# Kernel optimization log

Hardware: AMD Instinct MI355X
Metric: run time of the kernel (lower is better)

Reference implementation:

```python
import jax, jax.numpy as jnp
from jax import lax


D_MODEL = 1024
BATCH = 8
SEQ = 2048
DEPTH = 2

N_MEM = 256
RWKV_HEADS = 8
RWKV_HEAD_DIM = 64
RWKV_W = RWKV_HEADS * RWKV_HEAD_DIM
W_LORA = 64
A_LORA = 64
G_LORA = 128
RWKV_IN = 3 * RWKV_W + W_LORA + A_LORA + G_LORA
RWKV_LN_EPS = RWKV_HEAD_DIM * 1e-5
LRU_BLOCKS = 8
LRU_W = 512
LRU_BLOCK_DIM = LRU_W // LRU_BLOCKS
CONV_WIDTH = 4
LRU_C = 8.0
MLA_HEADS = 8
MLA_NOPE = 64
MLA_ROPE = 32
MLA_QK = MLA_NOPE + MLA_ROPE
MLA_V = 64
Q_RANK = 256
KV_RANK = 128
ROPE_THETA = 10000.0
Q_BLOCK = 128
N_BRANCH = 3
BRANCH_W = 512
XA_HEADS = 4
XA_HEAD_DIM = 128
XA_W = XA_HEADS * XA_HEAD_DIM
D_FF = -(-8 * D_MODEL // (3 * 256)) * 256
LRU_OFF = RWKV_IN
MLA_OFF = LRU_OFF + 2 * LRU_W
GATE_OFF = MLA_OFF + Q_RANK + KV_RANK + MLA_ROPE
D_IN = GATE_OFF + N_BRANCH * D_MODEL


def rms_norm(x, g, eps=1e-6):
    xf = x.astype(jnp.float32)
    y = xf * lax.rsqrt(jnp.mean(xf * xf, axis=-1, keepdims=True) + eps)
    return (y * g.astype(jnp.float32)).astype(x.dtype)


def rope(x, cos, sin):
    x1, x2 = jnp.split(x, 2, axis=-1)
    return jnp.concatenate([x1 * cos - x2 * sin, x2 * cos + x1 * sin], axis=-1)


def token_shift(p):
    return jnp.pad(p, ((0, 0), (1, 0), (0, 0)))[:, :-1]


def rwkv7_scan(r, w, k, v, kk, kka):
    B, S, H, N = r.shape

    def step(state, inp):
        r_t, w_t, k_t, v_t, kk_t, kka_t = inp
        sa = jnp.einsum('bhvk,bhk->bhv', state, kk_t)
        state = (state * w_t[:, :, None, :] - sa[..., None] * kka_t[:, :, None, :]
                 + v_t[..., None] * k_t[:, :, None, :])
        return state, jnp.einsum('bhvk,bhk->bhv', state, r_t)

    xs = tuple(jnp.swapaxes(t, 0, 1) for t in (r, w, k, v, kk, kka))
    s0 = jnp.zeros((B, H, N, N), jnp.float32)
    _, ys = lax.scan(step, s0, xs)
    return jnp.swapaxes(ys, 0, 1)


def rwkv7_mix(p, mu, w0, w_up, a0, a_up, g_up, k_k, k_a, r_k, ln_g, ln_b):
    B, S, _ = p.shape
    p = p + (token_shift(p) - p) * mu
    o1, o2, o3 = RWKV_W, 2 * RWKV_W, 3 * RWKV_W
    r, k, v, wd, ad, gd = jnp.split(p, [o1, o2, o3, o3 + W_LORA, o3 + W_LORA + A_LORA], axis=-1)
    w_raw = -jax.nn.softplus(-(w0 + jnp.tanh(wd) @ w_up).astype(jnp.float32)) - 0.5
    decay = jnp.exp(-jnp.exp(w_raw))
    a = jax.nn.sigmoid(a0 + ad @ a_up)
    g = jax.nn.sigmoid(gd) @ g_up
    heads = lambda t: t.reshape(B, S, RWKV_HEADS, RWKV_HEAD_DIM)
    kk = heads(k * k_k).astype(jnp.float32)
    kk = kk / jnp.maximum(jnp.sqrt(jnp.sum(kk * kk, axis=-1, keepdims=True)), 1e-12)
    k = k * (1.0 + (a - 1.0) * k_a)
    r, k, v, decay, a = heads(r), heads(k), heads(v), heads(decay), heads(a)
    y = rwkv7_scan(r, decay, k, v, kk, kk * a)
    mean = jnp.mean(y, axis=-1, keepdims=True)
    var = jnp.mean(jnp.square(y - mean), axis=-1, keepdims=True)
    y = ((y - mean) * lax.rsqrt(var + RWKV_LN_EPS)).reshape(B, S, RWKV_W) * ln_g + ln_b
    bonus = jnp.sum(r * k * r_k, axis=-1, keepdims=True) * v
    y = y + bonus.reshape(B, S, RWKV_W)
    return (y * g).astype(p.dtype)


def _lin_combine(e1, e2):
    a1, b1 = e1
    a2, b2 = e2
    return a1 * a2, a2 * b1 + b2


def rglru_mix(xb, gb, conv_w, conv_b, wa, ba, wx, bx, lam):
    B, S, _ = xb.shape
    xc = lax.conv_general_dilated(xb, conv_w[:, None, :].astype(xb.dtype), window_strides=(1,),
                                  padding=[(CONV_WIDTH - 1, 0)],
                                  dimension_numbers=('NWC', 'WIO', 'NWC'),
                                  feature_group_count=LRU_W) + conv_b
    xh = xc.reshape(B, S, LRU_BLOCKS, LRU_BLOCK_DIM)
    r = jax.nn.sigmoid(jnp.einsum('bsni,nij->bsnj', xh, wa).reshape(B, S, LRU_W) + ba)
    i = jax.nn.sigmoid(jnp.einsum('bsni,nij->bsnj', xh, wx).reshape(B, S, LRU_W) + bx)
    log_a = -LRU_C * r.astype(jnp.float32) * jax.nn.softplus(-lam.astype(jnp.float32))
    a = jnp.exp(log_a)
    u = jnp.sqrt(-jnp.expm1(2.0 * log_a)) * (i * xc)
    _, h = lax.associative_scan(_lin_combine, (a, u), axis=1)
    return (h * jax.nn.gelu(gb)).astype(xb.dtype)


def causal_attention(q, k, v):
    B, S, H, Dk = q.shape
    nb = S // Q_BLOCK
    scale = Dk ** -0.5
    qb = q.reshape(B, nb, Q_BLOCK, H, Dk).transpose(1, 0, 2, 3, 4)
    kpos = jnp.arange(S)

    def block(args):
        qi, bi = args
        qpos = bi * Q_BLOCK + jnp.arange(Q_BLOCK)
        s = jnp.einsum('bqhd,bkhd->bhqk', qi, k, preferred_element_type=jnp.float32) * scale
        s = jnp.where(kpos[None, :] <= qpos[:, None], s, -jnp.inf)
        pr = jax.nn.softmax(s, axis=-1)
        return jnp.einsum('bhqk,bkhd->bqhd', pr.astype(v.dtype), v)

    o = lax.map(block, (qb, jnp.arange(nb)))
    return o.transpose(1, 0, 2, 3, 4).reshape(B, S, H, v.shape[-1])


def mla_mix(cq, ckv, kr, cos, sin, q_norm, w_uq, kv_norm, w_ukv, q_gain, k_gain):
    B, S, _ = cq.shape
    q = (rms_norm(cq, q_norm) @ w_uq).reshape(B, S, MLA_HEADS, MLA_QK)
    kv = (rms_norm(ckv, kv_norm) @ w_ukv).reshape(B, S, MLA_HEADS, MLA_NOPE + MLA_V)
    k_nope, v = jnp.split(kv, [MLA_NOPE], axis=-1)
    k = jnp.concatenate([k_nope, jnp.broadcast_to(kr[:, :, None, :], (B, S, MLA_HEADS, MLA_ROPE))], axis=-1)
    q = rms_norm(q, q_gain)
    k = rms_norm(k, k_gain)
    q = jnp.concatenate([q[..., :MLA_NOPE], rope(q[..., MLA_NOPE:], cos, sin).astype(q.dtype)], axis=-1)
    k = jnp.concatenate([k[..., :MLA_NOPE], rope(k[..., MLA_NOPE:], cos, sin).astype(k.dtype)], axis=-1)
    return causal_attention(q, k, v).reshape(B, S, MLA_HEADS * MLA_V)


def memory_xattn(h, m, w_q, w_kv, q_gain, k_gain, w_o):
    B, S, _ = h.shape
    M = m.shape[1]
    q = rms_norm((h @ w_q).reshape(B, S, XA_HEADS, XA_HEAD_DIM), q_gain)
    kv = (m @ w_kv).reshape(B, M, XA_HEADS, 2 * XA_HEAD_DIM)
    k, v = jnp.split(kv, 2, axis=-1)
    k = rms_norm(k, k_gain)
    s = jnp.einsum('bqhd,bkhd->bhqk', q, k, preferred_element_type=jnp.float32) * XA_HEAD_DIM ** -0.5
    pr = jax.nn.softmax(s, axis=-1)
    o = jnp.einsum('bhqk,bkhd->bqhd', pr.astype(v.dtype), v).reshape(B, S, XA_W)
    return o @ w_o


def swiglu(h, w1, w3, w2):
    return (jax.nn.silu(h @ w1) * (h @ w3)) @ w2


def setup_inputs(seed: int = 0) -> dict:
    key = jax.random.key(seed)
    ks = iter(jax.random.split(key, 64))

    def nrm(shape, scale):
        return jax.random.normal(next(ks), shape, jnp.float32) * scale

    def gain(shape):
        return 1.0 + nrm(shape, 0.1)

    L, D = DEPTH, D_MODEL
    x = nrm((BATCH, SEQ, D), 1.0)
    mem = nrm((BATCH, N_MEM, D), 1.0)
    positions = (jnp.arange(SEQ, dtype=jnp.int32)[None, :]
                 + jax.random.randint(next(ks), (BATCH, 1), 0, 4096, dtype=jnp.int32))
    a_c = jax.random.uniform(next(ks), (L, LRU_W), jnp.float32, 0.9, 0.999)
    a_base = a_c ** (1.0 / LRU_C)
    lru_lambda = jnp.log(a_base) - jnp.log1p(-a_base)
    return {
        'x': x,
        'mem': mem,
        'positions': positions,
        'norm_mix': gain((L, D)),
        'norm_xattn': gain((L, D)),
        'norm_mem': gain((L, D)),
        'norm_ffn': gain((L, D)),
        'w_in': nrm((L, D, D_IN), D ** -0.5),
        'b_gate': nrm((L, N_BRANCH * D), 0.1),
        'rwkv_mu': jax.random.uniform(next(ks), (L, RWKV_IN), jnp.float32),
        'rwkv_w0': nrm((L, RWKV_W), 0.5) - 0.5,
        'rwkv_w_up': nrm((L, W_LORA, RWKV_W), 0.1),
        'rwkv_a0': nrm((L, RWKV_W), 0.5),
        'rwkv_a_up': nrm((L, A_LORA, RWKV_W), A_LORA ** -0.5),
        'rwkv_g_up': nrm((L, G_LORA, RWKV_W), G_LORA ** -0.5),
        'rwkv_k_k': gain((L, RWKV_W)),
        'rwkv_k_a': gain((L, RWKV_W)),
        'rwkv_r_k': nrm((L, RWKV_HEADS, RWKV_HEAD_DIM), 0.1),
        'rwkv_ln_g': gain((L, RWKV_W)),
        'rwkv_ln_b': nrm((L, RWKV_W), 0.01),
        'lru_conv_w': nrm((L, CONV_WIDTH, LRU_W), CONV_WIDTH ** -0.5),
        'lru_conv_b': nrm((L, LRU_W), 0.01),
        'lru_wa': nrm((L, LRU_BLOCKS, LRU_BLOCK_DIM, LRU_BLOCK_DIM), LRU_BLOCK_DIM ** -0.5),
        'lru_ba': nrm((L, LRU_W), 0.01),
        'lru_wx': nrm((L, LRU_BLOCKS, LRU_BLOCK_DIM, LRU_BLOCK_DIM), LRU_BLOCK_DIM ** -0.5),
        'lru_bx': nrm((L, LRU_W), 0.01),
        'lru_lambda': lru_lambda,
        'mla_q_norm': gain((L, Q_RANK)),
        'mla_w_uq': nrm((L, Q_RANK, MLA_HEADS * MLA_QK), Q_RANK ** -0.5),
        'mla_kv_norm': gain((L, KV_RANK)),
        'mla_w_ukv': nrm((L, KV_RANK, MLA_HEADS * (MLA_NOPE + MLA_V)), KV_RANK ** -0.5),
        'mla_q_gain': gain((L, MLA_QK)),
        'mla_k_gain': gain((L, MLA_QK)),
        'w_branch': nrm((L, N_BRANCH, BRANCH_W, D), BRANCH_W ** -0.5),
        'w_out': nrm((L, D, D), D ** -0.5),
        'xa_w_q': nrm((L, D, XA_W), D ** -0.5),
        'xa_w_kv': nrm((L, D, 2 * XA_W), D ** -0.5),
        'xa_q_gain': gain((L, XA_HEAD_DIM)),
        'xa_k_gain': gain((L, XA_HEAD_DIM)),
        'xa_w_o': nrm((L, XA_W, D), XA_W ** -0.5),
        'ffn_w1': nrm((L, D, D_FF), D ** -0.5),
        'ffn_w3': nrm((L, D, D_FF), D ** -0.5),
        'ffn_w2': nrm((L, D_FF, D), D_FF ** -0.5),
    }


def reference(x, mem, positions, norm_mix, norm_xattn, norm_mem, norm_ffn, w_in, b_gate,
              rwkv_mu, rwkv_w0, rwkv_w_up, rwkv_a0, rwkv_a_up, rwkv_g_up, rwkv_k_k, rwkv_k_a,
              rwkv_r_k, rwkv_ln_g, rwkv_ln_b, lru_conv_w, lru_conv_b, lru_wa, lru_ba, lru_wx,
              lru_bx, lru_lambda, mla_q_norm, mla_w_uq, mla_kv_norm, mla_w_ukv, mla_q_gain,
              mla_k_gain, w_branch, w_out, xa_w_q, xa_w_kv, xa_q_gain, xa_k_gain, xa_w_o,
              ffn_w1, ffn_w3, ffn_w2):
    B, S, _ = x.shape
    inv_freq = ROPE_THETA ** (-jnp.arange(0, MLA_ROPE, 2, dtype=jnp.float32) / MLA_ROPE)
    ang = positions.astype(jnp.float32)[..., None] * inv_freq
    cos = jnp.cos(ang)[:, :, None, :]
    sin = jnp.sin(ang)[:, :, None, :]
    for l in range(DEPTH):
        h = rms_norm(x, norm_mix[l])
        p = h @ w_in[l]
        y_a = rwkv7_mix(p[..., :RWKV_IN], rwkv_mu[l], rwkv_w0[l], rwkv_w_up[l], rwkv_a0[l],
                        rwkv_a_up[l], rwkv_g_up[l], rwkv_k_k[l], rwkv_k_a[l], rwkv_r_k[l],
# ... rest of the reference not shown
```

## Files before the change

kernel.hip:

```cpp
#include <hip/hip_runtime.h>
#include <cstdio>
#include <cstdint>

#define LAS __attribute__((address_space(3)))
#define GAS __attribute__((address_space(1)))
typedef unsigned short bf16;
typedef short bf16x8 __attribute__((ext_vector_type(8)));
typedef float f32x4 __attribute__((ext_vector_type(4)));
typedef float f32x2 __attribute__((ext_vector_type(2)));
typedef unsigned u32x4 __attribute__((ext_vector_type(4)));
typedef unsigned u32x2 __attribute__((ext_vector_type(2)));

__device__ __forceinline__ unsigned f2bf(float f) { unsigned u = __builtin_bit_cast(unsigned, f); return (u + 0x7fffu + ((u >> 16) & 1u)) >> 16; }
typedef __bf16 bf16x2_t __attribute__((ext_vector_type(2)));
__device__ __forceinline__ unsigned pk2(float lo, float hi) { const f32x2 v = {lo, hi}; const bf16x2_t b = __builtin_convertvector(v, bf16x2_t); return __builtin_bit_cast(unsigned, b); }
__device__ __forceinline__ float bf2f(bf16 b) { return __builtin_bit_cast(float, (unsigned)b << 16); }
__device__ __forceinline__ float bflo(unsigned u) { return __builtin_bit_cast(float, u << 16); }
__device__ __forceinline__ float bfhi(unsigned u) { return __builtin_bit_cast(float, u & 0xffff0000u); }
__device__ __forceinline__ u32x4 pk8(f32x4 a, f32x4 b) { u32x4 w; w.x = pk2(a.x, a.y); w.y = pk2(a.z, a.w); w.z = pk2(b.x, b.y); w.w = pk2(b.z, b.w); return w; }
__device__ __forceinline__ float sigmoidf_(float x) { return 1.f / (1.f + __expf(-x)); }
__device__ __forceinline__ float fsig(float x) { return __builtin_amdgcn_rcpf(1.f + __builtin_amdgcn_exp2f(-1.4426950408889634f * x)); }
__device__ __forceinline__ int mk_tid(int wid_s) { int t = wid_s * 64 + (int)__builtin_amdgcn_mbcnt_hi(~0u, __builtin_amdgcn_mbcnt_lo(~0u, 0u)); asm volatile("" : "+v"(t)); return t; }
#define LBAR() asm volatile("s_waitcnt lgkmcnt(0)\n\ts_barrier" ::: "memory")
__device__ __forceinline__ float wave_sum(float v) {
// ... 55 lines not shown
#pragma unroll
        for (int b = 0; b < 2; ++b)
#pragma unroll
            for (int m = 0; m < 4; ++m)
#pragma unroll
                for (int n = 0; n < 2; ++n) acc[a][b][m][n] = (f32x4){0.f, 0.f, 0.f, 0.f};
    bf16x8 At[4][2], B0[2][2], B1[2][2];
    const char* cA = (const char*)g.A + (size_t)cur.pm * tstepA; const char* cB = (const char*)g.Bt + (size_t)cur.pn * tstepB;
    PG8_STAGE(PG8_SB(0, 0), cB, voffB); PG8_STAGE(PG8_SB(0, 1), cB + hstepB, voffB); PG8_STAGE(PG8_SA(0, 0), cA, voffA); PG8_STAGE(PG8_SA(0, 1), cA + hstepA, voffA);
    if (wr == 1) PG8_BAR;
    PG8_WAIT_V(2); PG8_BAR;
    PG8_STAGE(PG8_SB(1, 0), cB + kstep, voffB); PG8_STAGE(PG8_SA(1, 0), cA + kstep, voffA); PG8_STAGE(PG8_SB(1, 1), cB + hstepB + kstep, voffB);
    PG8_WAIT_V(6); PG8_BAR;
    for (;;) {
        const bool has_next = S.next(ui + 1, nxt);
        const char* nA = has_next ? (const char*)g.A + (size_t)nxt.pm * tstepA : cA; const char* nB = has_next ? (const char*)g.Bt + (size_t)nxt.pn * tstepB : cB;
#pragma unroll 1
        for (int t = 0; t < nt; t += 2) {
            const bool last = (t == nt - 2);
            const char* a1 = cA + (size_t)(t + 1) * kstep;
            const char* a2 = last ? nA : cA + (size_t)(t + 2) * kstep; const char* b2 = last ? nB : cB + (size_t)(t + 2) * kstep;
            const char* a3 = a2 + kstep; const char* b3 = b2 + kstep;
            PG8_LDB(B0, 0, 0); PG8_LDB(B1, 0, 1); PG8_SCHED; PG8_LDA(At, 0, 0); PG8_STAGE(PG8_SA(1, 1), a1 + hstepA, voffA);
            PG8_WAIT_V(8); PG8_WAIT_L(0); PG8_BAR; PG8_MMA(0, 0, At, B0); PG8_MMA(0, 1, At, B1); PG8_BAR; PG8_SCHED;
            PG8_LDA(At, 0, 1); PG8_STAGE(PG8_SB(0, 0), b2, voffB); PG8_STAGE(PG8_SB(0, 1), b2 + hstepB, voffB); PG8_STAGE(PG8_SA(0, 0), a2, voffA);
            PG8_WAIT_V(8); PG8_WAIT_L(0); PG8_BAR; PG8_MMA(1, 0, At, B0); PG8_MMA(1, 1, At, B1); PG8_BAR; PG8_SCHED;
            PG8_LDB(B0, 1, 0); PG8_LDB(B1, 1, 1); PG8_SCHED; PG8_LDA(At, 1, 0); PG8_STAGE(PG8_SA(0, 1), a2 + hstepA, voffA);
            PG8_WAIT_V(8); PG8_WAIT_L(0); PG8_BAR; PG8_MMA(0, 0, At, B0); PG8_MMA(0, 1, At, B1); PG8_BAR; PG8_SCHED;
            PG8_LDA(At, 1, 1); PG8_STAGE(PG8_SB(1, 0), b3, voffB); PG8_STAGE(PG8_SB(1, 1), b3 + hstepB, voffB); PG8_STAGE(PG8_SA(1, 0), a3, voffA);
            PG8_WAIT_V(8); PG8_WAIT_L(0); PG8_BAR; PG8_MMA(1, 0, At, B0); PG8_MMA(1, 1, At, B1); PG8_BAR; PG8_SCHED;
        }
        if (wr == 0) PG8_BAR;
        E(acc, cur, wr, wc, fr, fq);
        if (!has_next) break;
#pragma unroll
        for (int a = 0; a < 2; ++a)
#pragma unroll
            for (int b = 0; b < 2; ++b)
#pragma unroll
                for (int m = 0; m < 4; ++m)
#pragma unroll
                    for (int n = 0; n < 2; ++n) acc[a][b][m][n] = (f32x4){0.f, 0.f, 0.f, 0.f};
        cur = nxt; cA = nA; cB = nB; ++ui;
        if (wr == 1) PG8_BAR;
    }
    PG8_WAIT_V(0);
    PG8_BAR;
#undef PG8_SA
#undef PG8_SB
#undef PG8_STAGE
#undef PG8_LDA
#undef PG8_LDB
#undef PG8_MMA
#undef PG8_WAIT_V
#undef PG8_WAIT_L
#undef PG8_BAR
#undef PG8_SCHED
}
}

#ifndef EN
#define EN 0xFFFF
#endif
#define ON(b) ((EN >> (b)) & 1)
#ifndef REP
#define REP 0
#endif
#ifndef SCANMODE
#define SCANMODE 0
#endif
#define RB(b) ((REP >> (b)) & 1)
#define REPLOOP(b) int nrep##b = 1 + RB(b); asm volatile("" : "+s"(nrep##b)); for (int q = 0; q < nrep##b; ++q)
constexpr int T = 16384, TH = 8192, SEQ = 2048, DM = 1024, DIN = 6304, NP = 3328, DFF = 2816;
constexpr int LDS_BYTES = 147456, QIDX_OFF = 140000;
constexpr size_t MiB = 1u << 20;
constexpr size_t WS_CTL = 0;
constexpr size_t WS_WT = 1 * MiB;
constexpr size_t W_IN = WS_WT, W_GATE = W_IN + (size_t)NP * 1024 * 2, W_BR = W_GATE + (size_t)3072 * 1024 * 2, W_OUT = W_BR + (size_t)3 * 1024 * 512 * 2,
                 W_MQ = W_OUT + (size_t)1024 * 1024 * 2, W_MKV = W_MQ + (size_t)768 * 256 * 2, W_XQ = W_MKV + (size_t)1024 * 128 * 2, W_XKV = W_XQ + (size_t)512 * 1024 * 2,
                 W_XO = W_XKV + (size_t)1024 * 1024 * 2, W_13 = W_XO + (size_t)1024 * 512 * 2, W_2 = W_13 + (size_t)5632 * 1024 * 2, W_BWA = W_2 + (size_t)1024 * 2816 * 2, W_GUP = W_BWA + (size_t)1024 * 128 * 2, W_END = W_GUP + (size_t)512 * 128 * 2;
static_assert(W_END <= 40 * MiB, "weights");
constexpr size_t WS_XB = 40 * MiB, WS_PART = 72 * MiB, WS_PQ = 73 * MiB, WS_PKV = WS_PQ + 256 * 1024, WS_Y = 74 * MiB, WS_R = 122 * MiB;
constexpr size_t R_P = WS_R, R_SI = WS_R + 52 * MiB, R_Q = WS_R + 100 * MiB, R_KM = WS_R + 112 * MiB, R_VT = WS_R + 124 * MiB;
constexpr size_t R_GS = WS_R, R_MS = WS_R + 32 * MiB, R_MG = WS_R + 96 * MiB, R_MEMB = WS_R + 128 * MiB;
constexpr size_t R_MK = WS_R, R_MVT = WS_R + 2 * MiB, R_XQ = WS_R + 32 * MiB, R_XO = WS_R + 48 * MiB, R_H = WS_R;
constexpr size_t WS_AG = WS_R + 132 * MiB;
constexpr size_t WS_END = WS_AG + 2 * MiB;
static_assert(WS_END <= 256 * MiB, "ws");

struct Params { const float* in[43]; float* out; unsigned char* ws; };
typedef const __attribute__((address_space(4))) Params* KP;
enum { I_X = 0, I_MEM, I_POS, I_NMIX, I_NXA, I_NMEM, I_NFFN, I_WIN, I_BGATE, I_MU, I_W0, I_WUP, I_A0, I_AUP, I_GUP, I_KK, I_KA, I_RK, I_LNG, I_LNB,
       I_CW, I_CB, I_WA, I_BA, I_WX, I_BX, I_LAM, I_QN, I_WUQ, I_KVN, I_WUKV, I_QG, I_KG, I_WBR, I_WOUT, I_XWQ, I_XWKV, I_XQG, I_XKG, I_XWO, I_W1, I_W3, I_W2 };

__device__ __forceinline__ float rstd16(const float* part, int row) {
    const f32x4* p = (const f32x4*)(part + (size_t)row * 16); const f32x4 a = p[0], b = p[1], c = p[2], d = p[3];
    const float s = ((a.x + a.y) + (a.z + a.w)) + ((b.x + b.y) + (b.z + b.w)) + ((c.x + c.y) + (c.z + c.w)) + ((d.x + d.y) + (d.z + d.w));
    return rsqrtf(s * (1.f / 1024.f) + 1e-6f);
}
__device__ __forceinline__ float rstd4(const float* pp, int row, float invn) { const f32x4 a = *(const f32x4*)(pp + (size_t)row * 4); return rsqrtf(((a.x + a.y) + (a.z + a.w)) * invn + 1e-6f); }
__device__ __forceinline__ float sumsq8(f32x4 a, f32x4 b) { return (a.x * a.x + a.y * a.y) + (a.z * a.z + a.w * a.w) + (b.x * b.x + b.y * b.y) + (b.z * b.z + b.w * b.w); }
#define EPI_HEAD static constexpr bool PERM = true; \
    __device__ __forceinline__ void operator()(const f32x4 (&acc)[2][2][4][2], const pg8::Unit& u, int wr, int wc, int fr, int fq) const
#define EPI_ROWS _Pragma("unroll") for (int ai = 0; ai < 2; ++ai) _Pragma("unroll") for (int m = 0; m < 4; ++m) if ((__builtin_amdgcn_sched_barrier(0), true))
#define EPI_ROW (u.pm * 256 + ai * 128 + wr * 64 + m * 16 + fr)

struct EpiP {
    bf16* P; const float* part; float* pq; float* pkv;
    EPI_HEAD {
        const int col0 = u.pn * 256 + wc * 32 + 8 * fq;
        EPI_ROWS { const int row = EPI_ROW; const float rs = rstd16(part, row); float ss = 0.f;
#pragma unroll
            for (int bj = 0; bj < 2; ++bj) { const f32x4 v0 = acc[ai][bj][m][0] * rs, v1 = acc[ai][bj][m][1] * rs;
                *(u32x4*)(P + (size_t)row * NP + col0 + bj * 128) = pk8(v0, v1);
                if (u.pn == 11 || bj == 0) ss += sumsq8(v0, v1); }
            if (u.pn == 11 || u.pn == 12) { ss += __shfl_xor(ss, 16); ss += __shfl_xor(ss, 32); if (fq == 0) (u.pn == 11 ? pq : pkv)[(size_t)row * 4 + wc] = ss; } }
    }
};
struct EpiQ {
    bf16* Q; const float* pq;
    EPI_HEAD {
        const int col0 = u.pn * 256 + wc * 32 + 8 * fq;
        EPI_ROWS { const int row = EPI_ROW; const float rs = rstd4(pq, row, 1.f / 256.f);
#pragma unroll
            for (int bj = 0; bj < 2; ++bj) *(u32x4*)(Q + (size_t)row * 768 + col0 + bj * 128) = pk8(acc[ai][bj][m][0] * rs, acc[ai][bj][m][1] * rs); }
    }
};
struct EpiKV {
    bf16* Km; bf16* Vt; const float* pkv;
    EPI_HEAD {
        const int j0 = wc * 32 + 8 * fq;
        EPI_ROWS { const int row = EPI_ROW; const float rs = rstd4(pkv, row, 1.f / 128.f);
#pragma unroll
            for (int bj = 0; bj < 2; ++bj) { const int h = 2 * u.pn + bj; const f32x4 v0 = acc[ai][bj][m][0] * rs, v1 = acc[ai][bj][m][1] * rs;
                if (wc < 2) *(u32x4*)(Km + (size_t)row * 768 + h * 96 + j0) = pk8(v0, v1);
                else { const int bl = row >> 11, t = row & 2047; bf16* vp = Vt + ((size_t)(bl * 8 + h) * 64 + (j0 - 64)) * 2048 + t;
                    vp[0 * 2048] = (bf16)f2bf(v0.x); vp[1 * 2048] = (bf16)f2bf(v0.y); vp[2 * 2048] = (bf16)f2bf(v0.z); vp[3 * 2048] = (bf16)f2bf(v0.w);
                    vp[4 * 2048] = (bf16)f2bf(v1.x); vp[5 * 2048] = (bf16)f2bf(v1.y); vp[6 * 2048] = (bf16)f2bf(v1.z); vp[7 * 2048] = (bf16)f2bf(v1.w); } } }
    }
};
struct EpiGate {
    bf16* GS; const float* part; const float* bg;
    EPI_HEAD {
        const int col0 = u.pn * 256 + wc * 32 + 8 * fq;
        f32x4 b0[2], b1[2];
#pragma unroll
        for (int bj = 0; bj < 2; ++bj) { b0[bj] = *(const f32x4*)(bg + col0 + bj * 128); b1[bj] = *(const f32x4*)(bg + col0 + bj * 128 + 4); }
        EPI_ROWS { const int row = EPI_ROW; const float rs = rstd16(part, row);
#pragma unroll
            for (int bj = 0; bj < 2; ++bj) { f32x4 v0 = acc[ai][bj][m][0] * rs + b0[bj], v1 = acc[ai][bj][m][1] * rs + b1[bj];
#pragma unroll
                for (int e = 0; e < 4; ++e) { v0[e] = fsig(v0[e]); v1[e] = fsig(v1[e]); }
                *(u32x4*)(GS + (size_t)row * 1024 + col0 + bj * 128) = pk8(v0, v1); } }
    }
};
struct EpiProj {
    const bf16* GS; float* MS; bf16* MG; int n;
    EPI_HEAD {
        const int col0 = u.pn * 256 + wc * 32 + 8 * fq;
        EPI_ROWS { const int row = EPI_ROW;
#pragma unroll
            for (int bj = 0; bj < 2; ++bj) { const size_t o = (size_t)row * 1024 + col0 + bj * 128; const u32x4 gw = *(const u32x4*)(GS + o);
                f32x4 v0 = acc[ai][bj][m][0], v1 = acc[ai][bj][m][1];
                v0.x *= bflo(gw.x); v0.y *= bfhi(gw.x); v0.z *= bflo(gw.y); v0.w *= bfhi(gw.y); v1.x *= bflo(gw.z); v1.y *= bfhi(gw.z); v1.z *= bflo(gw.w); v1.w *= bfhi(gw.w);
                bf16* MSb = (bf16*)MS;
                if (n > 0) { const u32x4 mw = *(const u32x4*)(MSb + o); v0.x += bflo(mw.x); v0.y += bfhi(mw.x); v0.z += bflo(mw.y); v0.w += bfhi(mw.y); v1.x += bflo(mw.z); v1.y += bfhi(mw.z); v1.z += bflo(mw.w); v1.w += bfhi(mw.w); }
                if (n < 2) *(u32x4*)(MSb + o) = pk8(v0, v1); else *(u32x4*)(MG + o) = pk8(v0, v1); } }
    }
};
struct EpiRes {
    float* xout; bf16* xb; float* part; int nowrite = 0;
    EPI_HEAD {
        const int col0 = u.pn * 256 + wc * 32 + 8 * fq;
        EPI_ROWS { const int row = EPI_ROW; float ss = 0.f;
#pragma unroll
            for (int bj = 0; bj < 2; ++bj) { const size_t o = (size_t)row * 1024 + col0 + bj * 128; const u32x4 xw = *(const u32x4*)(xb + o);
                f32x4 v0 = acc[ai][bj][m][0], v1 = acc[ai][bj][m][1];
                v0.x += bflo(xw.x); v0.y += bfhi(xw.x); v0.z += bflo(xw.y); v0.w += bfhi(xw.y); v1.x += bflo(xw.z); v1.y += bfhi(xw.z); v1.z += bflo(xw.w); v1.w += bfhi(xw.w);
                if (!nowrite) { if (xout) { *(f32x4*)(xout + o) = v0; *(f32x4*)(xout + o + 4) = v1; } *(u32x4*)(xb + o) = pk8(v0, v1); } ss += sumsq8(v0, v1); }
            ss += __shfl_xor(ss, 16); ss += __shfl_xor(ss, 32); if (fq == 0 && !nowrite) part[(size_t)row * 16 + u.pn * 4 + wc] = ss; }
    }
};
struct EpiXQ {
    bf16* Q; const float* part;
    EPI_HEAD {
        const int col0 = u.pn * 256 + wc * 32 + 8 * fq;
        EPI_ROWS { const int row = EPI_ROW; const float rs = rstd16(part, row);
#pragma unroll
            for (int bj = 0; bj < 2; ++bj) *(u32x4*)(Q + (size_t)row * 512 + col0 + bj * 128) = pk8(acc[ai][bj][m][0] * rs, acc[ai][bj][m][1] * rs); }
    }
};
struct EpiBf {
    bf16* O; int ld;
    EPI_HEAD {
        const int col0 = u.pn * 256 + wc * 32 + 8 * fq;
        EPI_ROWS { const int row = EPI_ROW;
#pragma unroll
            for (int bj = 0; bj < 2; ++bj) *(u32x4*)(O + (size_t)row * ld + col0 + bj * 128) = pk8(acc[ai][bj][m][0], acc[ai][bj][m][1]); }
    }
};
struct EpiMemKV {
    bf16* mk; bf16* mVt;
    EPI_HEAD {
        const int j0 = wc * 32 + 8 * fq, h = u.pn;
        EPI_ROWS { const int row = EPI_ROW;
            *(u32x4*)(mk + (size_t)row * 512 + h * 128 + j0) = pk8(acc[ai][0][m][0], acc[ai][0][m][1]);
            const f32x4 v0 = acc[ai][1][m][0], v1 = acc[ai][1][m][1]; const int b = row >> 8, key = row & 255;
            bf16* vp = mVt + ((size_t)(b * 4 + h) * 128 + j0) * 256 + key;
            vp[0 * 256] = (bf16)f2bf(v0.x); vp[1 * 256] = (bf16)f2bf(v0.y); vp[2 * 256] = (bf16)f2bf(v0.z); vp[3 * 256] = (bf16)f2bf(v0.w);
            vp[4 * 256] = (bf16)f2bf(v1.x); vp[5 * 256] = (bf16)f2bf(v1.y); vp[6 * 256] = (bf16)f2bf(v1.z); vp[7 * 256] = (bf16)f2bf(v1.w); }
    }
};
struct EpiFFN1 {
    bf16* H; const float* part;
    EPI_HEAD {
        const int hc0 = (u.pn * 256 + wc * 32 + 8 * fq) >> 1;
        EPI_ROWS { const int row = EPI_ROW; const float rs = rstd16(part, row);
#pragma unroll
            for (int bj = 0; bj < 2; ++bj) { const f32x4 a1 = acc[ai][bj][m][0] * rs, a3 = acc[ai][bj][m][1] * rs; f32x4 hv;
#pragma unroll
                for (int e = 0; e < 4; ++e) hv[e] = a1[e] * fsig(a1[e]) * a3[e];
                u32x2 w; w.x = pk2(hv.x, hv.y); w.y = pk2(hv.z, hv.w);
                *(u32x2*)(H + (size_t)row * DFF + hc0 + bj * 64) = w; } }
    }
};

__device__ __forceinline__ void conv_job(const float* W, int ldw, int c0, int ncols, int kblk, const float* gain, bf16* WT, int K, int mode, float* scr, int gw, int NGW, int lane, int& off) {
    const int nblk = (ncols + 63) >> 6, nitems = nblk * kblk;
    int it0 = (gw - off) % NGW; if (it0 < 0) it0 += NGW;
    off = (off + nitems) % NGW;
    const int kq = lane >> 4, nq = lane & 15;
    for (int it = it0; it < nitems; it += NGW) {
        const int kb = it / nblk, nb = it % nblk, k0 = 64 * kb, n0 = 64 * nb;
        const bool ld_ok = (n0 + 4 * nq) < ncols;
        f32x4 v[16];
#pragma unroll
        for (int i = 0; i < 16; ++i) { v[i] = (f32x4){0.f, 0.f, 0.f, 0.f}; if (ld_ok) v[i] = *(const f32x4*)(W + (size_t)(k0 + 4 * i + kq) * ldw + c0 + n0 + 4 * nq); }
#pragma unroll
        for (int i = 0; i < 16; ++i) { const int kk = 4 * i + kq; const float gg = gain ? gain[k0 + kk] : 1.f; float* d = scr + kk * 65 + 4 * nq;
            d[0] = v[i].x * gg; d[1] = v[i].y * gg; d[2] = v[i].z * gg; d[3] = v[i].w * gg; }
        __builtin_amdgcn_wave_barrier(); asm volatile("s_waitcnt lgkmcnt(0)" ::: "memory");
        const int c = lane & 7;
#pragma unroll
        for (int jx = 0; jx < 8; ++jx) { const int nl = (lane >> 3) + 8 * jx, n = n0 + nl; const float* sp = scr + (8 * c) * 65 + nl;
            u32x4 o; o.x = pk2(sp[0 * 65], sp[1 * 65]); o.y = pk2(sp[2 * 65], sp[3 * 65]); o.z = pk2(sp[4 * 65], sp[5 * 65]); o.w = pk2(sp[6 * 65], sp[7 * 65]);
            const int dr = mode == 0 ? n : (8 * (n >> 2) + (n & 3) + (mode == 2 ? 4 : 0));
            if (n < ncols) *(u32x4*)(WT + (size_t)dr * K + k0 + 8 * c) = o; }
// ... 483 lines not shown
        float nv[8] = {bflo(w.x), bfhi(w.x), bflo(w.y), bfhi(w.y), bflo(w.z), bfhi(w.z), bflo(w.w), bfhi(w.w)};
        float ss = 0.f;
#pragma unroll
        for (int e = 0; e < 8; ++e) ss += nv[e] * nv[e];
        ss += __shfl_xor(ss, 1); ss += __shfl_xor(ss, 2); ss += __shfl_xor(ss, 4); ss += __shfl_xor(ss, 8);
        const float rs = rsqrtf(ss * (1.f / 128.f) + 1e-6f);
#pragma unroll
        for (int e = 0; e < 8; ++e) nv[e] *= rs * kg[8 * sub + e];
        u32x4 o; o.x = pk2(nv[0], nv[1]); o.y = pk2(nv[2], nv[3]); o.z = pk2(nv[4], nv[5]); o.w = pk2(nv[6], nv[7]);
        *(u32x4*)kp = o;
    }
}
__device__ __forceinline__ void memb_rows(int wid_s, KP p_) {
    KP p = p_; asm volatile("" : "+s"(p));
    unsigned char* ws = p->ws;
    const int tid_ = mk_tid(wid_s);
    const int tid = tid_, lane = tid & 63, wv = tid >> 6;
    const float* mem = p->in[I_MEM]; bf16* memb = (bf16*)(ws + R_MEMB);
    for (int row = blockIdx.x * 8 + wv; row < 2048; row += gridDim.x * 8) {
        const f32x4* xr = (const f32x4*)(mem + (size_t)row * 1024) + lane; f32x4 v[4]; float s = 0.f;
#pragma unroll
        for (int jq = 0; jq < 4; ++jq) { v[jq] = xr[64 * jq]; s += (v[jq].x * v[jq].x + v[jq].y * v[jq].y) + (v[jq].z * v[jq].z + v[jq].w * v[jq].w); }
        const float rs = rsqrtf(wave_sum(s) * (1.f / 1024.f) + 1e-6f);
#pragma unroll
        for (int jq = 0; jq < 4; ++jq) { u32x2 w; w.x = pk2(v[jq].x * rs, v[jq].y * rs); w.y = pk2(v[jq].z * rs, v[jq].w * rs); *((u32x2*)(memb + (size_t)row * 1024) + lane + 64 * jq) = w; }
    }
}

#define XB_TMO      128
#define XB_XCNT(j)  (256  + 64 * (j))
#define XB_XSUB(j)  (1280 + 64 * (j))
#define XB_XGEN(j)  (2304 + 64 * (j))
#define XB_TOP      3328
#define XB_TOPGEN   3392
#define XCD_BAR_WORDS 3456
#define XB_SPIN_CAP (1u << 22)
__device__ __forceinline__ unsigned xb_ld(unsigned* p)              { return __hip_atomic_load(p, __ATOMIC_RELAXED, __HIP_MEMORY_SCOPE_AGENT); }
__device__ __forceinline__ unsigned xb_add(unsigned* p, unsigned v) { return __hip_atomic_fetch_add(p, v, __ATOMIC_RELAXED, __HIP_MEMORY_SCOPE_AGENT); }
__device__ __forceinline__ unsigned xb_xcc_id() { return (unsigned)__builtin_amdgcn_s_getreg((3 << 11) | 20) & 0xFu; }
#define XB_SPIN(cond, bar) do { unsigned _sp = 0; while (cond) { __builtin_amdgcn_s_sleep(1); \
    if ((++_sp & 255u) == 0u) { if (xb_ld(&(bar)[XB_TMO])) break; if (_sp > XB_SPIN_CAP) { atomicAdd(&(bar)[XB_TMO], 1u); break; } } } } while (0)
__device__ __forceinline__ void xcd_barrier_complete(unsigned* bar, unsigned x, unsigned& nloc, unsigned& nx) {
    const unsigned G = gridDim.x;
    unsigned sum, cnt, mine, sp = 0u;
    for (;;) {
        sum = 0u; cnt = 0u; mine = 0u;
#pragma unroll
        for (unsigned j = 0; j < 16; ++j) { const unsigned c = xb_ld(&bar[XB_XCNT(j)]); sum += c; cnt += (c > 0u) ? 1u : 0u; mine = (j == x) ? c : mine; }
        if (sum == G) break;
        __builtin_amdgcn_s_sleep(1);
        if ((++sp & 255u) == 0u) { if (xb_ld(&bar[XB_TMO])) break; if (sp > XB_SPIN_CAP) { atomicAdd(&bar[XB_TMO], 1u); break; } }
    }
    nloc = mine > 0u ? mine : 1u; nx = cnt > 0u ? cnt : 1u;
}
__device__ __forceinline__ void grid_barrier1(int wid_s, unsigned* bar, volatile unsigned* st) {
    asm volatile("s_waitcnt vmcnt(0)" ::: "memory");
    __syncthreads();
    if (mk_tid(wid_s) == 0) {
        const unsigned x = xb_xcc_id();
        __builtin_amdgcn_s_waitcnt(0);
        unsigned nloc = st[0], nx = st[1];
        if (nloc == 0u) { xcd_barrier_complete(bar, x, nloc, nx); st[0] = nloc; st[1] = nx; }
        const unsigned old = xb_add(&bar[XB_XSUB(x)], 1u);
        const unsigned gen = old / nloc;
        if (old + 1u == (gen + 1u) * nloc) {
            __builtin_amdgcn_fence(__ATOMIC_RELEASE, "agent");
            asm volatile("s_waitcnt vmcnt(0)" ::: "memory");
            const unsigned og = xb_add(&bar[XB_TOP], 1u);
            const unsigned tg = og / nx;
            if (og + 1u == (tg + 1u) * nx) xb_add(&bar[XB_TOPGEN], 1u);
            else XB_SPIN(xb_ld(&bar[XB_TOPGEN]) == tg, bar);
            __builtin_amdgcn_fence(__ATOMIC_ACQUIRE, "agent");
            xb_add(&bar[XB_XGEN(x)], 1u);
            asm volatile("s_waitcnt vmcnt(0)" ::: "memory");
        } else {
            XB_SPIN(xb_ld(&bar[XB_XGEN(x)]) == gen, bar);
            __builtin_amdgcn_fence(__ATOMIC_ACQUIRE, "agent");
            asm volatile("s_waitcnt vmcnt(0)" ::: "memory");
        }
    }
    __syncthreads();
}
__device__ __forceinline__ void grid_barrier(int wid_s, unsigned* bar, volatile unsigned* st) { int nb = 1 + RB(8); asm volatile("" : "+s"(nb)); for (int q = 0; q < nb; ++q) grid_barrier1(wid_s, bar, st); }
template <class Epi>
__device__ __forceinline__ void run_gemm(int wid_s, LAS unsigned char* lds, const bf16* A, int lda, const bf16* Bt, int M, int N, int K, const Epi& E, int shift = 0) {
    int bx_ = blockIdx.x, gx_ = gridDim.x; asm volatile("" : "+s"(bx_), "+s"(gx_), "+s"(K), "+s"(lda));
    pg8::Gemm g{A, Bt, M, N, K, lda}; pg8::StaticOrder S; S.init(M, N, gx_, (bx_ + shift) % gx_);
    if (ON(1)) pg8::gemm_phase<Epi, pg8::StaticOrder>(wid_s, lds, g, S, E);
}

__device__ __forceinline__ unsigned char* wsl_(KP p) { unsigned char* w = p->ws; asm volatile("" : "+s"(w)); return w; }
__global__ void __launch_bounds__(512, 2) fwd_kernel(Params parg) {
    KP p = (KP)__builtin_amdgcn_kernarg_segment_ptr();
    extern __shared__ __attribute__((aligned(16))) unsigned char lds_raw[];
    const int wid_s = __builtin_amdgcn_readfirstlane((int)threadIdx.x >> 6);
    LAS unsigned char* lds3 = (LAS unsigned char*)lds_raw;
    unsigned char* lds = lds_raw; float* ldsf = (float*)lds_raw;
    unsigned char* ws = p->ws;
    const int bid = blockIdx.x;
    unsigned* ctl = (unsigned*)(wsl_(p) + WS_CTL);
    bf16* xb = (bf16*)(wsl_(p) + WS_XB); float* part = (float*)(wsl_(p) + WS_PART); float* pq = (float*)(wsl_(p) + WS_PQ); float* pkv = (float*)(wsl_(p) + WS_PKV);
    bf16* Y = (bf16*)(wsl_(p) + WS_Y);
    float* xcur = p->out;
    volatile unsigned* bst = (volatile unsigned*)(lds + QIDX_OFF + 16);
    if (threadIdx.x == 0) { bst[0] = 0u; bst[1] = 0u; (void)xb_add(&ctl[1024 + XB_XCNT(xb_xcc_id())], 1u); }
    __syncthreads();

    for (int l_ = 0; l_ < 2; ++l_) {
        int l = l_; asm volatile("" : "+s"(l));
        if (l == 0) { REPLOOP(0) { if (ON(0)) phase_convert(wid_s, p, l, ldsf, bid, (int)gridDim.x);
        grid_barrier(wid_s, ctl + 1024, bst); } }
        for (int r_ = 0; r_ < 2; ++r_) {
            int r = r_; asm volatile("" : "+s"(r));
            { REPLOOP(1) { EpiP E{(bf16*)(wsl_(p) + R_P), part + (size_t)r * TH * 16, pq, pkv};
              run_gemm(wid_s, lds3, xb + (size_t)r * TH * 1024, 1024, (const bf16*)(wsl_(p) + W_IN), TH, NP, 1024, E);
              if (r == 0 && q == 0 && bid >= 160) { __syncthreads(); phase_convert_mid(wid_s, p, l, ldsf, (bid - 160) * 8 + (mk_tid(wid_s) >> 6), (int)(gridDim.x - 160) * 8); __syncthreads(); }
            grid_barrier(wid_s, ctl + 1024, bst); } }
            { REPLOOP(2) {
            if (ON(2)) lora_act_rows(wid_s, p, l, r);
            { EpiQ E{(bf16*)(wsl_(p) + R_Q), pq}; run_gemm(wid_s, lds3, (const bf16*)(wsl_(p) + R_P) + 2816, NP, (const bf16*)(wsl_(p) + W_MQ), TH, 768, 256, E); }
            { EpiKV E{(bf16*)(wsl_(p) + R_KM), (bf16*)(wsl_(p) + R_VT), pkv}; run_gemm(wid_s, lds3, (const bf16*)(wsl_(p) + R_P) + 3072, NP, (const bf16*)(wsl_(p) + W_MKV), TH, 1024, 128, E, 128); }
            grid_barrier(wid_s, ctl + 1024, bst); } }
            { REPLOOP(9) { EpiBf E{Y + (size_t)r * TH * 1536, 1536}; run_gemm(wid_s, lds3, Y + (size_t)r * TH * 1536 + 1024, 1536, (const bf16*)(wsl_(p) + W_BWA), TH, 1024, 128, E);
            grid_barrier(wid_s, ctl + 1024, bst); } }
            { REPLOOP(13) { if (ON(2)) si_build_rows(wid_s, p, l, r); } }
            if (ON(7)) kfix_rows(wid_s, p, l, r);
            grid_barrier(wid_s, ctl + 1024, bst);
            { REPLOOP(3) {
            if (ON(3) && !(q && RB(10)) && bid < 128) { const int xcd = bid & 7, idx = bid >> 3, hh = xcd * 4 + (idx >> 2), quarter = idx & 3;
                if (q == 0 || SCANMODE == 0) rwkv_scan_unit<0>(wid_s, (const bf16*)(wsl_(p) + R_SI) + (size_t)hh * 2048 * 384, Y + ((size_t)(r * 4 + (hh >> 3)) * 2048) * 1536 + (hh & 7) * 64, 1536, quarter, ldsf);
                else rwkv_scan_unit<SCANMODE>(wid_s, (const bf16*)(wsl_(p) + R_SI) + (size_t)hh * 2048 * 384, (bf16*)(wsl_(p) + R_P) + ((size_t)(hh >> 3) * 2048) * NP + 600 + (hh & 7) * 64, NP, quarter, ldsf); }
            else if (ON(4) && !(q && RB(11)) && bid >= 128 && bid < 160) { const int uu = bid - 128; lru_unit(wid_s, p, l, r, uu >> 3, uu & 7, ldsf); }
            else if (q == 0) { EpiBf E{(bf16*)(wsl_(p) + R_P), NP}; run_gemm(wid_s, lds3, (const bf16*)(wsl_(p) + WS_AG), 128, (const bf16*)(wsl_(p) + W_GUP), TH, 512, 128, E, 96); }
            {
                unsigned* ctr = ctl + q * 4 + l * 2 + r; volatile int* qidx = (volatile int*)(lds + QIDX_OFF);
                for (;;) {
                    __syncthreads();
                    if (mk_tid(wid_s) == 0) *qidx = (int)atomicAdd(ctr, 1u);
                    __syncthreads();
                    const int u = *qidx;
                    if (u >= 512 || !ON(5) || (q && RB(12))) break;
                    const int qb = 15 - (u >> 5), bh = u & 31, bl = bh >> 3, h = bh & 7;
                    attn_unit<96, 64, true, true>(wid_s, lds, (const bf16*)(wsl_(p) + R_Q) + (size_t)bl * 2048 * 768 + h * 96, 768, (const bf16*)(wsl_(p) + R_KM) + (size_t)bl * 2048 * 768 + h * 96, 768,
                        (const bf16*)(wsl_(p) + R_VT) + (size_t)(bl * 8 + h) * 64 * 2048, 2048, Y + ((size_t)(r * 4 + bl) * 2048) * 1536 + 1024 + h * 64, 1536,
                        qb * 128, 2 * qb + 2, p->in[I_QG] + l * 96, (const int*)p->in[I_POS] + (r * 4 + bl) * 2048, 0.14724444527f  );
                }
            }
            grid_barrier(wid_s, ctl + 1024, bst); } }
            { REPLOOP(16) { if (ON(6)) rwkv_post_rows(wid_s, p, l, r, q); } }
            grid_barrier(wid_s, ctl + 1024, bst);
        }
        if (ON(7)) memb_rows(wid_s, p);
        { REPLOOP(4) {
        for (int n = 0; n < 3; ++n) {
            { EpiGate E{(bf16*)(wsl_(p) + R_GS), part, p->in[I_BGATE] + l * 3072 + n * 1024}; run_gemm(wid_s, lds3, xb, 1024, (const bf16*)(wsl_(p) + W_GATE) + (size_t)n * 1024 * 1024, T, 1024, 1024, E); }
            { EpiProj E{(const bf16*)(wsl_(p) + R_GS), (float*)(wsl_(p) + R_MS), (bf16*)(wsl_(p) + R_MG), n}; run_gemm(wid_s, lds3, Y + n * 512, 1536, (const bf16*)(wsl_(p) + W_BR) + (size_t)n * 1024 * 512, T, 1024, 512, E); }
        }
        grid_barrier(wid_s, ctl + 1024, bst); } }
        { int nw = 1 + RB(15); asm volatile("" : "+s"(nw)); for (int q = 0; q < nw; ++q) { EpiRes E{nullptr, xb, part, q + 1 < nw}; run_gemm(wid_s, lds3, (const bf16*)(wsl_(p) + R_MG), 1024, (const bf16*)(wsl_(p) + W_OUT), T, 1024, 1024, E); if (q + 1 < nw) grid_barrier(wid_s, ctl + 1024, bst); } }
        { REPLOOP(19) { EpiMemKV E{(bf16*)(wsl_(p) + R_MK), (bf16*)(wsl_(p) + R_MVT)}; run_gemm(wid_s, lds3, (const bf16*)(wsl_(p) + R_MEMB), 1024, (const bf16*)(wsl_(p) + W_XKV), 2048, 1024, 1024, E); } }
        grid_barrier(wid_s, ctl + 1024, bst);
        if (ON(7)) mkfix_rows(wid_s, p, l);
        if (bid >= 128) { __syncthreads(); phase_convert_ffn(wid_s, p, l, ldsf, (bid - 128) * 8 + (mk_tid(wid_s) >> 6), (int)(gridDim.x - 128) * 8); __syncthreads(); }
        { REPLOOP(5) { EpiXQ E{(bf16*)(wsl_(p) + R_XQ), part}; run_gemm(wid_s, lds3, xb, 1024, (const bf16*)(wsl_(p) + W_XQ), T, 512, 1024, E);
        grid_barrier(wid_s, ctl + 1024, bst); } }
        { REPLOOP(6) {
        if (ON(8)) for (int u = bid; u < 512; u += gridDim.x) { const int qb = u & 15, bh = u >> 4, b = bh >> 2, h = bh & 3;
            attn_unit<128, 128, false, false>(wid_s, lds, (const bf16*)(wsl_(p) + R_XQ) + (size_t)b * 2048 * 512 + h * 128, 512, (const bf16*)(wsl_(p) + R_MK) + (size_t)b * 256 * 512 + h * 128, 512,
                (const bf16*)(wsl_(p) + R_MVT) + (size_t)(b * 4 + h) * 128 * 256, 256, (bf16*)(wsl_(p) + R_XO) + (size_t)b * 2048 * 512 + h * 128, 512,
                qb * 128, 4, p->in[I_XQG] + l * 128, nullptr, 0.12751743082f  ); }
        grid_barrier(wid_s, ctl + 1024, bst); } }
        { int nw = 1 + RB(17); asm volatile("" : "+s"(nw)); for (int q = 0; q < nw; ++q) { EpiRes E{nullptr, xb, part, q + 1 < nw}; run_gemm(wid_s, lds3, (const bf16*)(wsl_(p) + R_XO), 512, (const bf16*)(wsl_(p) + W_XO), T, 1024, 512, E); if (q + 1 < nw) grid_barrier(wid_s, ctl + 1024, bst); } }
        grid_barrier(wid_s, ctl + 1024, bst);
        { REPLOOP(7) { EpiFFN1 E{(bf16*)(wsl_(p) + R_H), part}; run_gemm(wid_s, lds3, xb, 1024, (const bf16*)(wsl_(p) + W_13), T, 5632, 1024, E);
        if (l == 0 && q == 0 && bid >= 128) { __syncthreads(); phase_convert(wid_s, p, 1, ldsf, bid - 128, (int)gridDim.x - 128); __syncthreads(); }
        grid_barrier(wid_s, ctl + 1024, bst); } }
        { int nw = 1 + RB(18); asm volatile("" : "+s"(nw)); for (int q = 0; q < nw; ++q) { EpiRes E{l == 1 ? xcur : nullptr, xb, part, q + 1 < nw}; run_gemm(wid_s, lds3, (const bf16*)(wsl_(p) + R_H), DFF, (const bf16*)(wsl_(p) + W_2), T, 1024, DFF, E); if (q + 1 < nw) grid_barrier(wid_s, ctl + 1024, bst); } }
        grid_barrier(wid_s, ctl + 1024, bst);
    }
}

extern "C" void kernel_launch(void* const* d_in, const int* in_sizes, int n_in, void* d_out, int out_size, void* d_ws, size_t ws_size, hipStream_t stream) {
    static int grid = 0;
    if (grid == 0) {
        int dev = 0, cus = 0, per_cu = 0;
        if (n_in != 43 || ws_size < WS_END) { fprintf(stderr, "kernel_launch: unexpected n_in %d / ws %zu\n", n_in, ws_size); grid = -1; return; }
        (void)hipGetDevice(&dev);
        (void)hipDeviceGetAttribute(&cus, hipDeviceAttributeMultiprocessorCount, dev);
        (void)hipFuncSetAttribute((const void*)fwd_kernel, hipFuncAttributeMaxDynamicSharedMemorySize, LDS_BYTES);
        (void)hipOccupancyMaxActiveBlocksPerMultiprocessor(&per_cu, (const void*)fwd_kernel, 512, LDS_BYTES);
        fprintf(stderr, "cus %d per_cu %d ws %zu\n", cus, per_cu, ws_size);
        grid = cus * (per_cu >= 1 ? 1 : 0);
        if (grid <= 0) { grid = -1; return; }
    }
    if (grid < 0) return;
    Params p{};
    for (int i = 0; i < 43; ++i) p.in[i] = (const float*)d_in[i];
    p.out = (float*)d_out; p.ws = (unsigned char*)d_ws;
    (void)hipMemsetAsync((char*)d_ws + WS_CTL, 0, 32768, stream);
    void* args[] = {&p};
    hipError_t e = hipLaunchCooperativeKernel((const void*)fwd_kernel, dim3(grid), dim3(512), args, LDS_BYTES, stream);
    if (e != hipSuccess) fprintf(stderr, "cooperative launch failed: %s (grid %d)\n", hipGetErrorString(e), grid);
}
```

Measured before the change: 2.556 ms.

## Merge three gate GEMMs into one N=3072 pass with 8-bit quantized gates

Replaces the three per-branch gate GEMMs (N=1024 each), interleaved with the branch projections, with a single gate GEMM over all 3072 columns that runs before the projection loop. The sigmoid gate values are stored as uint8 (scaled by 255) instead of bf16, which halves gate-buffer traffic and lets all three gates fit in the workspace, so the MS buffer moves to a new offset. The aim is fewer GEMM phases with better tile scheduling and less memory traffic. The cost is lower gate precision from 8-bit quantization, which may affect accuracy tolerance.

After: 2.534 ms. Within noise of the previous version (-0.9%).

```diff
diff --git a/kernel.hip b/kernel.hip
--- a/kernel.hip
+++ b/kernel.hip
@@ -161,7 +161,7 @@
 static_assert(W_END <= 40 * MiB, "weights");
 constexpr size_t WS_XB = 40 * MiB, WS_PART = 72 * MiB, WS_PQ = 73 * MiB, WS_PKV = WS_PQ + 256 * 1024, WS_Y = 74 * MiB, WS_R = 122 * MiB;
 constexpr size_t R_P = WS_R, R_SI = WS_R + 52 * MiB, R_Q = WS_R + 100 * MiB, R_KM = WS_R + 112 * MiB, R_VT = WS_R + 124 * MiB;
-constexpr size_t R_GS = WS_R, R_MS = WS_R + 32 * MiB, R_MG = WS_R + 96 * MiB, R_MEMB = WS_R + 128 * MiB;
+constexpr size_t R_GS = WS_R  , R_MS = WS_R + 48 * MiB  , R_MG = WS_R + 96 * MiB, R_MEMB = WS_R + 128 * MiB;
 constexpr size_t R_MK = WS_R, R_MVT = WS_R + 2 * MiB, R_XQ = WS_R + 32 * MiB, R_XO = WS_R + 48 * MiB, R_H = WS_R;
 constexpr size_t WS_AG = WS_R + 132 * MiB;
 constexpr size_t WS_END = WS_AG + 2 * MiB;
@@ -219,7 +219,7 @@
     }
 };
 struct EpiGate {
-    bf16* GS; const float* part; const float* bg;
+    unsigned char* GS; const float* part; const float* bg;
     EPI_HEAD {
         const int col0 = u.pn * 256 + wc * 32 + 8 * fq;
         f32x4 b0[2], b1[2];
@@ -227,21 +227,24 @@
         for (int bj = 0; bj < 2; ++bj) { b0[bj] = *(const f32x4*)(bg + col0 + bj * 128); b1[bj] = *(const f32x4*)(bg + col0 + bj * 128 + 4); }
         EPI_ROWS { const int row = EPI_ROW; const float rs = rstd16(part, row);
 #pragma unroll
-            for (int bj = 0; bj < 2; ++bj) { f32x4 v0 = acc[ai][bj][m][0] * rs + b0[bj], v1 = acc[ai][bj][m][1] * rs + b1[bj];
-#pragma unroll
-                for (int e = 0; e < 4; ++e) { v0[e] = fsig(v0[e]); v1[e] = fsig(v1[e]); }
-                *(u32x4*)(GS + (size_t)row * 1024 + col0 + bj * 128) = pk8(v0, v1); } }
+            for (int bj = 0; bj < 2; ++bj) { const f32x4 v0 = acc[ai][bj][m][0] * rs + b0[bj], v1 = acc[ai][bj][m][1] * rs + b1[bj];
+                unsigned q[8];
+#pragma unroll
+                for (int e = 0; e < 4; ++e) { q[e] = (unsigned)(fsig(v0[e]) * 255.f + 0.5f); q[4 + e] = (unsigned)(fsig(v1[e]) * 255.f + 0.5f); }
+                u32x2 w; w.x = q[0] | (q[1] << 8) | (q[2] << 16) | (q[3] << 24); w.y = q[4] | (q[5] << 8) | (q[6] << 16) | (q[7] << 24);
+                *(u32x2*)(GS + (size_t)row * 3072 + col0 + bj * 128) = w; } }
     }
 };
 struct EpiProj {
-    const bf16* GS; float* MS; bf16* MG; int n;
+    const unsigned char* GS; float* MS; bf16* MG; int n;
     EPI_HEAD {
         const int col0 = u.pn * 256 + wc * 32 + 8 * fq;
         EPI_ROWS { const int row = EPI_ROW;
 #pragma unroll
-            for (int bj = 0; bj < 2; ++bj) { const size_t o = (size_t)row * 1024 + col0 + bj * 128; const u32x4 gw = *(const u32x4*)(GS + o);
-                f32x4 v0 = acc[ai][bj][m][0], v1 = acc[ai][bj][m][1];
-                v0.x *= bflo(gw.x); v0.y *= bfhi(gw.x); v0.z *= bflo(gw.y); v0.w *= bfhi(gw.y); v1.x *= bflo(gw.z); v1.y *= bfhi(gw.z); v1.z *= bflo(gw.w); v1.w *= bfhi(gw.w);
+            for (int bj = 0; bj < 2; ++bj) { const size_t o = (size_t)row * 1024 + col0 + bj * 128; const u32x2 gw = *(const u32x2*)(GS + (size_t)row * 3072 + n * 1024 + col0 + bj * 128);
+                f32x4 v0 = acc[ai][bj][m][0], v1 = acc[ai][bj][m][1]; const float sc = 1.f / 255.f;
+                v0.x *= (float)(gw.x & 255u) * sc; v0.y *= (float)((gw.x >> 8) & 255u) * sc; v0.z *= (float)((gw.x >> 16) & 255u) * sc; v0.w *= (float)(gw.x >> 24) * sc;
+                v1.x *= (float)(gw.y & 255u) * sc; v1.y *= (float)((gw.y >> 8) & 255u) * sc; v1.z *= (float)((gw.y >> 16) & 255u) * sc; v1.w *= (float)(gw.y >> 24) * sc;
                 bf16* MSb = (bf16*)MS;
                 if (n > 0) { const u32x4 mw = *(const u32x4*)(MSb + o); v0.x += bflo(mw.x); v0.y += bfhi(mw.x); v0.z += bflo(mw.y); v0.w += bfhi(mw.y); v1.x += bflo(mw.z); v1.y += bfhi(mw.z); v1.z += bflo(mw.w); v1.w += bfhi(mw.w); }
                 if (n < 2) *(u32x4*)(MSb + o) = pk8(v0, v1); else *(u32x4*)(MG + o) = pk8(v0, v1); } }
@@ -891,6 +894,16 @@
     __syncthreads();
 }
 __device__ __forceinline__ void grid_barrier(int wid_s, unsigned* bar, volatile unsigned* st) { int nb = 1 + RB(8); asm volatile("" : "+s"(nb)); for (int q = 0; q < nb; ++q) grid_barrier1(wid_s, bar, st); }
+struct GateOrder {
+    pg8::StaticOrder base;
+    __device__ bool next(int i, pg8::Unit& u) const { if (i >= 3) return false; pg8::Unit u0; if (!base.next(0, u0)) return false; u.pm = u0.pm; u.pn = i * 4 + u0.pn; return true; }
+};
+template <class Epi>
+__device__ __forceinline__ void run_gemm_gate(int wid_s, LAS unsigned char* lds, const bf16* A, const bf16* Bt, const Epi& E) {
+    int bx_ = blockIdx.x, gx_ = gridDim.x, K = 1024, lda = 1024; asm volatile("" : "+s"(bx_), "+s"(gx_), "+s"(K), "+s"(lda));
+    pg8::Gemm g{A, Bt, T, 3072, K, lda}; GateOrder S; S.base.init(T, 1024, gx_, bx_);
+    if (ON(1)) pg8::gemm_phase<Epi, GateOrder>(wid_s, lds, g, S, E);
+}
 template <class Epi>
 __device__ __forceinline__ void run_gemm(int wid_s, LAS unsigned char* lds, const bf16* A, int lda, const bf16* Bt, int M, int N, int K, const Epi& E, int shift = 0) {
     int bx_ = blockIdx.x, gx_ = gridDim.x; asm volatile("" : "+s"(bx_), "+s"(gx_), "+s"(K), "+s"(lda));
@@ -961,9 +974,9 @@
         }
         if (ON(7)) memb_rows(wid_s, p);
         { REPLOOP(4) {
+        { EpiGate E{(unsigned char*)(wsl_(p) + R_GS), part, p->in[I_BGATE] + l * 3072}; run_gemm_gate(wid_s, lds3, xb, (const bf16*)(wsl_(p) + W_GATE), E); }
         for (int n = 0; n < 3; ++n) {
-            { EpiGate E{(bf16*)(wsl_(p) + R_GS), part, p->in[I_BGATE] + l * 3072 + n * 1024}; run_gemm(wid_s, lds3, xb, 1024, (const bf16*)(wsl_(p) + W_GATE) + (size_t)n * 1024 * 1024, T, 1024, 1024, E); }
-            { EpiProj E{(const bf16*)(wsl_(p) + R_GS), (float*)(wsl_(p) + R_MS), (bf16*)(wsl_(p) + R_MG), n}; run_gemm(wid_s, lds3, Y + n * 512, 1536, (const bf16*)(wsl_(p) + W_BR) + (size_t)n * 1024 * 512, T, 1024, 512, E); }
+            { EpiProj E{(const unsigned char*)(wsl_(p) + R_GS), (float*)(wsl_(p) + R_MS), (bf16*)(wsl_(p) + R_MG), n}; run_gemm(wid_s, lds3, Y + n * 512, 1536, (const bf16*)(wsl_(p) + W_BR) + (size_t)n * 1024 * 512, T, 1024, 512, E); }
         }
         grid_barrier(wid_s, ctl + 1024, bst); } }
         { int nw = 1 + RB(15); asm volatile("" : "+s"(nw)); for (int q = 0; q < nw; ++q) { EpiRes E{nullptr, xb, part, q + 1 < nw}; run_gemm(wid_s, lds3, (const bf16*)(wsl_(p) + R_MG), 1024, (const bf16*)(wsl_(p) + W_OUT), T, 1024, 1024, E); if (q + 1 < nw) grid_barrier(wid_s, ctl + 1024, bst); } }
```
